# Optimization experiments

Measured on AMD Instinct MI355X. Metric: run time of the kernel, lower is better.

The kernel has to match this reference:

```python
import math
import jax, jax.numpy as jnp
from jax import lax

D_MODEL = 1024
BATCH = 2
SEQ = 8192
DEPTH = 4

N_MIXERS = 3
D_FF = 2816
LN_EPS = 1e-5
DEEPNORM_ALPHA = (2 * DEPTH) ** 0.25
DEEPNORM_BETA = (8 * DEPTH) ** -0.25
MACARON_WEIGHT = 0.5

SSM_EXPAND = 2
SSM_D_INNER = SSM_EXPAND * D_MODEL
SSM_HEAD_DIM = 64
SSM_HEADS = SSM_D_INNER // SSM_HEAD_DIM
SSM_GROUPS = 4
SSM_HEADS_PER_GROUP = SSM_HEADS // SSM_GROUPS
SSM_D_STATE = 128
SSM_CONV = 4
SSM_CHUNK = 256
SSM_CONV_DIM = SSM_D_INNER + 2 * SSM_GROUPS * SSM_D_STATE
SSM_IN_DIM = 2 * SSM_D_INNER + 2 * SSM_GROUPS * SSM_D_STATE + SSM_HEADS

ATT_HEAD_DIM = 64
FOX_HEADS = D_MODEL // ATT_HEAD_DIM
FOX_Q_BLOCK = 128
MOBA_HEADS = D_MODEL // ATT_HEAD_DIM
MOBA_BLOCK = 256
MOBA_TOPK = 3
MOBA_Q_BLOCK = 32

N_SSM_LAYERS = (DEPTH + 2) // 3
N_FOX_LAYERS = (DEPTH + 1) // 3
N_MOBA_LAYERS = DEPTH // 3


def layer_norm(x, g, b):
    xf = x.astype(jnp.float32)
    mu = jnp.mean(xf, -1, keepdims=True)
    var = jnp.mean(jnp.square(xf - mu), -1, keepdims=True)
    return ((xf - mu) * lax.rsqrt(var + LN_EPS) * g + b).astype(x.dtype)


def swiglu(x, w_gate, w_up, w_down):
    return (jax.nn.silu(x @ w_gate) * (x @ w_up)) @ w_down


def segsum(a):
    T = a.shape[-1]
    cs = jnp.cumsum(a, axis=-1)
    diff = cs[..., :, None] - cs[..., None, :]
    return jnp.where(jnp.tril(jnp.ones((T, T), dtype=bool)), diff, -jnp.inf)


def ssd_chunked(xdt, adt, b, c):
    Bsz, S, G, R, P = xdt.shape
    N = b.shape[-1]
    Q = SSM_CHUNK
    nc = -(-S // Q)
    pad = nc * Q - S
    padseq = lambda t: jnp.pad(t, [(0, 0), (0, pad)] + [(0, 0)] * (t.ndim - 2))
    xdt, adt, b, c = padseq(xdt), padseq(adt), padseq(b), padseq(c)
    xdt = xdt.reshape(Bsz, nc, Q, G, R, P)
    b = b.reshape(Bsz, nc, Q, G, N)
    c = c.reshape(Bsz, nc, Q, G, N)
    a_t = adt.reshape(Bsz, nc, Q, G, R).transpose(0, 1, 3, 4, 2)
    a_cs = jnp.cumsum(a_t, axis=-1)
    decay_in = jnp.exp(segsum(a_t))
    cb = jnp.einsum('bclgn,bcsgn->bcgls', c, b)
    m = cb[:, :, :, None] * decay_in
    y_diag = jnp.einsum('bcgrls,bcsgrp->bclgrp', m, xdt)
    decay_to_end = jnp.exp(a_cs[..., -1:] - a_cs).transpose(0, 1, 4, 2, 3)
    states = jnp.einsum('bcsgn,bcsgrp->bcgrpn', b, xdt * decay_to_end[..., None])
    states = jnp.concatenate([jnp.zeros_like(states[:, :1]), states], axis=1)
    a_last = jnp.pad(a_cs[..., -1].transpose(0, 2, 3, 1), [(0, 0), (0, 0), (0, 0), (1, 0)])
    chunk_decay = jnp.exp(segsum(a_last))
    states = jnp.einsum('bgrzc,bcgrpn->bzgrpn', chunk_decay, states)[:, :-1]
    decay_out = jnp.exp(a_cs).transpose(0, 1, 4, 2, 3)
    y_off = jnp.einsum('bclgn,bcgrpn->bclgrp', c, states) * decay_out[..., None]
    return (y_diag + y_off).reshape(Bsz, nc * Q, G, R, P)[:, :S]


def mamba2_mixer(x, w_in, conv_w, conv_b, dt_bias, a_log, d_skip, norm_w, w_out):
    Bsz, S, _ = x.shape
    G, R, P, N = SSM_GROUPS, SSM_HEADS_PER_GROUP, SSM_HEAD_DIM, SSM_D_STATE
    f32 = jnp.float32
    zxbcdt = x @ w_in
    z, xbc, dt = jnp.split(zxbcdt, [SSM_D_INNER, SSM_D_INNER + SSM_CONV_DIM], axis=-1)
    xbc = lax.conv_general_dilated(
        xbc, conv_w[:, None, :], window_strides=(1,), padding=[(SSM_CONV - 1, 0)],
        dimension_numbers=('NWC', 'WIO', 'NWC'), feature_group_count=SSM_CONV_DIM) + conv_b
    xbc = jax.nn.silu(xbc)
    xs, b_ssm, c_ssm = jnp.split(xbc, [SSM_D_INNER, SSM_D_INNER + G * N], axis=-1)
    dt = jax.nn.softplus(dt.astype(f32) + dt_bias.astype(f32))
    a = -jnp.exp(a_log.astype(f32))
    xh = xs.astype(f32).reshape(Bsz, S, G, R, P)
    bg = b_ssm.astype(f32).reshape(Bsz, S, G, N)
    cg = c_ssm.astype(f32).reshape(Bsz, S, G, N)
    y = ssd_chunked(xh * dt.reshape(Bsz, S, G, R)[..., None], (dt * a).reshape(Bsz, S, G, R), bg, cg)
    y = y + xh * d_skip.astype(f32).reshape(G, R)[:, :, None]
    y = y.reshape(Bsz, S, SSM_D_INNER) * jax.nn.silu(z.astype(f32))
    yg = y.reshape(Bsz, S, G, SSM_D_INNER // G)
    yg = yg * lax.rsqrt(jnp.mean(jnp.square(yg), -1, keepdims=True) + LN_EPS)
    y = yg.reshape(Bsz, S, SSM_D_INNER) * norm_w
    return y.astype(x.dtype) @ w_out


def fox_attention(x, w_in, b_f, w_out):
    Bsz, S, _ = x.shape
    H, Dh, QB = FOX_HEADS, ATT_HEAD_DIM, FOX_Q_BLOCK
    f32 = jnp.float32
    proj = x @ w_in
    q, k, v, f_logit = jnp.split(proj, [H * Dh, 2 * H * Dh, 3 * H * Dh], axis=-1)
    to_heads = lambda t: t.reshape(Bsz, S, H, Dh).transpose(0, 2, 1, 3).astype(f32)
    q, k, v = to_heads(q), to_heads(k), to_heads(v)
    log_f = jax.nn.log_sigmoid(f_logit.astype(f32) + b_f.astype(f32))
    cum = jnp.cumsum(log_f, axis=1).transpose(0, 2, 1)
    scale = Dh ** -0.5
    kpos = jnp.arange(S)

    def block(i):
        start = i * QB
        qb = lax.dynamic_slice_in_dim(q, start, QB, axis=2)
        cq = lax.dynamic_slice_in_dim(cum, start, QB, axis=2)
        logits = jnp.einsum('bhqd,bhkd->bhqk', qb, k) * scale + (cq[..., :, None] - cum[..., None, :])
        qpos = start + jnp.arange(QB)
        logits = jnp.where(kpos[None, :] <= qpos[:, None], logits, -jnp.inf)
        p = jax.nn.softmax(logits, axis=-1)
        return jnp.einsum('bhqk,bhkd->bhqd', p, v)

    o = lax.map(block, jnp.arange(S // QB))
    o = o.transpose(1, 0, 3, 2, 4).reshape(Bsz, S, H * Dh)
    return o.astype(x.dtype) @ w_out


def moba_attention(x, w_in, w_out):
    Bsz, S, _ = x.shape
    H, Dh, L, QB = MOBA_HEADS, ATT_HEAD_DIM, MOBA_BLOCK, MOBA_Q_BLOCK
    f32 = jnp.float32
    proj = x @ w_in
    q, k, v = jnp.split(proj, [H * Dh, 2 * H * Dh], axis=-1)
    to_heads = lambda t: t.reshape(Bsz, S, H, Dh).transpose(0, 2, 1, 3).astype(f32)
    q, k, v = to_heads(q), to_heads(k), to_heads(v)
    nb = -(-S // L)
    pad = nb * L - S
    k_blk = jnp.pad(k, [(0, 0), (0, 0), (0, pad), (0, 0)]).reshape(Bsz, H, nb, L, Dh)
    v_blk = jnp.pad(v, [(0, 0), (0, 0), (0, pad), (0, 0)]).reshape(Bsz, H, nb, L, Dh)
    k_mean = jnp.mean(k_blk, axis=3)
    k_sel_n = min(MOBA_TOPK, nb)
    scale = Dh ** -0.5
    bi = jnp.arange(Bsz)[:, None, None, None]
    hi = jnp.arange(H)[None, :, None, None]
    blk_ids = jnp.arange(nb)

    def chunk(i):
        start = i * QB
        own = start // L
        qc = lax.dynamic_slice_in_dim(q, start, QB, axis=2)
        gate = jnp.einsum('bhqd,bhnd->bhqn', qc, k_mean)
        gate = jnp.where(blk_ids < own, gate, -jnp.inf)
        _, idx = lax.top_k(gate, k_sel_n)
        valid = jnp.arange(k_sel_n) < own
        k_sel = k_blk[bi, hi, idx]
        v_sel = v_blk[bi, hi, idx]
        s_past = jnp.einsum('bhqd,bhqnld->bhqnl', qc, k_sel) * scale
        s_past = jnp.where(valid[:, None], s_past, -jnp.inf).reshape(Bsz, H, QB, k_sel_n * L)
        k_own = lax.dynamic_index_in_dim(k_blk, own, axis=2, keepdims=False)
        v_own = lax.dynamic_index_in_dim(v_blk, own, axis=2, keepdims=False)
        s_own = jnp.einsum('bhqd,bhld->bhql', qc, k_own) * scale
        qpos = start + jnp.arange(QB)
        kpos = own * L + jnp.arange(L)
        s_own = jnp.where(kpos[None, :] <= qpos[:, None], s_own, -jnp.inf)
        p = jax.nn.softmax(jnp.concatenate([s_past, s_own], axis=-1), axis=-1)
        o = jnp.einsum('bhqm,bhqmd->bhqd', p[..., :k_sel_n * L], v_sel.reshape(Bsz, H, QB, k_sel_n * L, Dh))
        return o + jnp.einsum('bhql,bhld->bhqd', p[..., k_sel_n * L:], v_own)

    o = lax.map(chunk, jnp.arange(S // QB))
    o = o.transpose(1, 0, 3, 2, 4).reshape(Bsz, S, H * Dh)
    return o.astype(x.dtype) @ w_out


def setup_inputs(seed: int = 0) -> dict:
    key = jax.random.key(seed)
    ks = jax.random.split(key, 20)
    f32 = jnp.float32
    nrm = lambda k, shape, s: jax.random.normal(k, shape, f32) * s
    x = nrm(ks[0], (BATCH, SEQ, D_MODEL), 1.0)
    ffn_w_gate = nrm(ks[1], (DEPTH, 2, D_MODEL, D_FF), D_MODEL ** -0.5)
    ffn_w_up = nrm(ks[2], (DEPTH, 2, D_MODEL, D_FF), D_MODEL ** -0.5)
    ffn_w_down = nrm(ks[3], (DEPTH, 2, D_FF, D_MODEL), D_FF ** -0.5 * DEEPNORM_BETA)
    ln_g = 1.0 + nrm(ks[4], (DEPTH, 3, D_MODEL), 0.02)
    ln_b = nrm(ks[5], (DEPTH, 3, D_MODEL), 0.02)
    ssm_w_in = nrm(ks[6], (N_SSM_LAYERS, D_MODEL, SSM_IN_DIM), D_MODEL ** -0.5)
    ssm_conv_w = nrm(ks[7], (N_SSM_LAYERS, SSM_CONV, SSM_CONV_DIM), SSM_CONV ** -0.5)
    ssm_conv_b = nrm(ks[8], (N_SSM_LAYERS, SSM_CONV_DIM), 0.02)
    dt0 = jnp.exp(jax.random.uniform(ks[9], (N_SSM_LAYERS, SSM_HEADS), f32, math.log(1e-3), math.log(1e-1)))
    ssm_dt_bias = dt0 + jnp.log(-jnp.expm1(-dt0))
    ssm_a_log = jnp.log(jax.random.uniform(ks[10], (N_SSM_LAYERS, SSM_HEADS), f32, 1.0, 16.0))
    ssm_d = 1.0 + nrm(ks[11], (N_SSM_LAYERS, SSM_HEADS), 0.1)
    ssm_norm_w = 1.0 + nrm(ks[12], (N_SSM_LAYERS, SSM_D_INNER), 0.02)
    ssm_w_out = nrm(ks[13], (N_SSM_LAYERS, SSM_D_INNER, D_MODEL), SSM_D_INNER ** -0.5 * DEEPNORM_BETA)
    fox_w_in = nrm(ks[14], (N_FOX_LAYERS, D_MODEL, 3 * FOX_HEADS * ATT_HEAD_DIM + FOX_HEADS), D_MODEL ** -0.5)
    fox_b_f = jax.random.uniform(ks[15], (N_FOX_LAYERS, FOX_HEADS), f32, 1.0, 6.0)
    fox_w_out = nrm(ks[16], (N_FOX_LAYERS, FOX_HEADS * ATT_HEAD_DIM, D_MODEL), (FOX_HEADS * ATT_HEAD_DIM) ** -0.5 * DEEPNORM_BETA)
    moba_w_in = nrm(ks[17], (N_MOBA_LAYERS, D_MODEL, 3 * MOBA_HEADS * ATT_HEAD_DIM), D_MODEL ** -0.5)
    moba_w_out = nrm(ks[18], (N_MOBA_LAYERS, MOBA_HEADS * ATT_HEAD_DIM, D_MODEL), (MOBA_HEADS * ATT_HEAD_DIM) ** -0.5 * DEEPNORM_BETA)
    return {'x': x, 'ffn_w_gate': ffn_w_gate, 'ffn_w_up': ffn_w_up, 'ffn_w_down': ffn_w_down,
            'ln_g': ln_g, 'ln_b': ln_b,
            'ssm_w_in': ssm_w_in, 'ssm_conv_w': ssm_conv_w, 'ssm_conv_b': ssm_conv_b,
            'ssm_dt_bias': ssm_dt_bias, 'ssm_a_log': ssm_a_log, 'ssm_d': ssm_d,
            'ssm_norm_w': ssm_norm_w, 'ssm_w_out': ssm_w_out,
            'fox_w_in': fox_w_in, 'fox_b_f': fox_b_f, 'fox_w_out': fox_w_out,
            'moba_w_in': moba_w_in, 'moba_w_out': moba_w_out}


# ... rest of the reference not shown
```

## Files before the change

### kernel.hip

```cpp
#include <hip/hip_runtime.h>
#include <hip/hip_cooperative_groups.h>
#include <cstdio>
#include <cstdint>
namespace cg = cooperative_groups;
#ifndef MK_MULTI
#define MK_MULTI 0
#endif
namespace pg8 {
#define PG8_LAS __attribute__((address_space(3)))
typedef unsigned short bf16_t;
typedef short bf16x8 __attribute__((ext_vector_type(8)));
typedef float f32x4 __attribute__((ext_vector_type(4)));
typedef unsigned u32x4 __attribute__((ext_vector_type(4)));
constexpr int BM = 256, BK = 64, HALF = 128, HTB = HALF * BK * 2  , STAGE_BYTES = 8 * HTB, NXCD = 8, WGM = 8;

__host__ __device__ __forceinline__ int lds_byte(int r, int c) { const int st = (r >> 4) * 2 + (c >> 5), rr = r & 15, cc = c & 31, ob = rr * 64 + cc * 2; return st * 1024 + (ob ^ (((ob >> 9) & 1) << 5)); }
__host__ __device__ __forceinline__ void stage_rc(int b, int& R, int& C) { const int st = b / 1024, sb = b % 1024, swz = sb ^ (((sb >> 9) & 1) << 5); R = (st >> 1) * 16 + swz / 64; C = (st & 1) * 32 + (swz % 64) / 2; }
__host__ __device__ __forceinline__ int perm32(int rho) { const int n = rho >> 4, i = rho & 15; return 8 * (i >> 2) + 4 * n + (i & 3); }

struct Unit { int pm, pn; };
struct Gemm { const bf16_t* A; const bf16_t* Bt; int M, N, K; };

struct StaticOrder {
    int nM, nN, nwg, G, c;
// ... 325 lines not shown
    for (int i = 0; i < 32; ++i) {
        const int kk = 2 * i + (lane >> 5);
        float v = nn < N ? W[(size_t)(k0 + kk) * N + nn] : 0.f;
        if (kscale) v *= kscale[k0 + kk];
        scr[kk * 33 + (lane & 31)] = v;
    }
    asm volatile("s_waitcnt lgkmcnt(0)" ::: "memory");
    const int c = lane & 7;
#pragma unroll
    for (int j = 0; j < 4; ++j) {
        const int n = (lane >> 3) + 8 * j; const LAS float* s = scr + (8 * c) * 33 + n;
        u32x4 o; o.x = pk2(s[0 * 33], s[1 * 33]); o.y = pk2(s[2 * 33], s[3 * 33]); o.z = pk2(s[4 * 33], s[5 * 33]); o.w = pk2(s[6 * 33], s[7 * 33]);
        *(u32x4*)(WT + (size_t)(dst_row0 + n) * K + k0 + 8 * c) = o;
    }
    asm volatile("s_waitcnt lgkmcnt(0)" ::: "memory");
}
struct MatD { const float* W; int K, N; bf16* WT; int kind; const float* ks; };
__device__ __forceinline__ MatD get_mat(const Args& a, int L, int mi) {
    MatD d; d.ks = nullptr; d.kind = 0;
    const int kind = L % 3, j = L / 3;
    unsigned char* ws = a.ws; asm volatile("" : "+s"(ws));
    if (mi < 6) {
        const int h = mi / 3, t = mi % 3; const size_t lo = (size_t)(L * 2 + h) * DM * DFF;
        if (t == 0) { d.W = a.wg + lo; d.K = DM; d.N = DFF; d.WT = (bf16*)(ws + (h ? WS_WGU1 : WS_WGU0)); d.kind = 1; }
        else if (t == 1) { d.W = a.wu + lo; d.K = DM; d.N = DFF; d.WT = (bf16*)(ws + (h ? WS_WGU1 : WS_WGU0)); d.kind = 2; }
        else { d.W = a.wd + lo; d.K = DFF; d.N = DM; d.WT = (bf16*)(ws + (h ? WS_WD1 : WS_WD0)); }
    } else if (mi == 6) {
        d.K = DM; d.WT = (bf16*)(ws + WS_WIN);
        if (kind == 0) { d.W = a.ssm_win + (size_t)j * DM * 5152; d.N = 5152; }
        else if (kind == 1) { d.W = a.fox_win + (size_t)j * DM * 3088; d.N = 3088; }
        else { d.W = a.moba_win + (size_t)j * DM * 3072; d.N = 3072; }
    } else {
        d.N = DM; d.WT = (bf16*)(ws + WS_WOUT);
        if (kind == 0) { d.W = a.ssm_wout + (size_t)j * 2048 * DM; d.K = 2048; d.ks = a.ssm_nw + j * 2048; }
        else if (kind == 1) { d.W = a.fox_wout + (size_t)j * DM * DM; d.K = DM; }
        else { d.W = a.moba_wout + (size_t)j * DM * DM; d.K = DM; }
    }
    return d;
}
__device__ __forceinline__ void convert_layer(const Args& a, int L, LAS unsigned char* lds, int gw, int NGW, int wid, int lane) {
    LAS float* scr = (LAS float*)(lds + wid * 8448);
    for (int mi = 0; mi < 8; ++mi) {
        const MatD d = get_mat(a, L, mi);
        const int nnb = (d.N + 31) / 32, cnt = (d.K / 64) * nnb;
        for (int it = gw; it < cnt; it += NGW) {
            const int kb = it / nnb, nb = it % nnb, n0 = nb * 32;
            const int dr = d.kind == 0 ? n0 : ((n0 >> 7) * 256 + (n0 & 127) + (d.kind == 2 ? 128 : 0));
            tr_item(d.W, d.K, d.N, d.WT, dr, d.ks, scr, kb * 64, n0, lane);
        }
    }
}

__device__ __forceinline__ void ln_pass(float* out, bf16* h16, const float* g, const float* bta, int gw, int NGW, int lane) {
    for (int row = gw; row < MTOK; row += NGW) {
        f32x4* xr = (f32x4*)(out + (size_t)row * DM) + lane;
        f32x4 v[4]; float s = 0.f;
#pragma unroll
        for (int j = 0; j < 4; ++j) { v[j] = xr[64 * j]; s += (v[j][0] + v[j][1]) + (v[j][2] + v[j][3]); }
        const float mean = wave_sum(s) * (1.f / DM); float s2 = 0.f;
#pragma unroll
        for (int j = 0; j < 4; ++j) { v[j] = v[j] - mean; s2 += (v[j][0] * v[j][0] + v[j][1] * v[j][1]) + (v[j][2] * v[j][2] + v[j][3] * v[j][3]); }
        const float rstd = 1.f / sqrtf(wave_sum(s2) * (1.f / DM) + LN_EPS);
        u32x2* o8 = (u32x2*)(h16 + (size_t)row * DM) + lane;
#pragma unroll
        for (int j = 0; j < 4; ++j) {
            const f32x4 gg = *((const f32x4*)g + lane + 64 * j), bb = *((const f32x4*)bta + lane + 64 * j);
            const f32x4 y = v[j] * rstd * gg + bb;
            xr[64 * j] = y;
            u32x2 p; p.x = pk2(y[0], y[1]); p.y = pk2(y[2], y[3]); o8[64 * j] = p;
        }
    }
}

__device__ __forceinline__ void conv_phase(const Args& a, int jj, int bid, int G, int tid, int wid, int lane) {
    unsigned char* ws = a.ws; asm volatile("" : "+s"(ws));
    const bf16* XBC = (const bf16*)(ws + WS_XBC);
    bf16* XT = (bf16*)(ws + WS_XT); bf16* BM = (bf16*)(ws + WS_BM); bf16* CMm = (bf16*)(ws + WS_CM); bf16* BT = (bf16*)(ws + WS_BT);
    const float* cw = a.ssm_cw + (size_t)jj * 4 * 3072; const float* cb = a.ssm_cb + (size_t)jj * 3072;
    for (int u = bid; u < 1536; u += G) {
        const int slab = u % 6, tt = (u / 6) % 128, b = u / 768;
        const int cp = tid & 255, tg = tid >> 8, ch = slab * 512 + 2 * cp, t0 = tt * 64 + tg * 32;
        float w0[4], w1[4];
#pragma unroll
        for (int k = 0; k < 4; ++k) { w0[k] = cw[k * 3072 + ch]; w1[k] = cw[k * 3072 + ch + 1]; }
        const float b0 = cb[ch], b1 = cb[ch + 1];
        const unsigned* src = (const unsigned*)(XBC + (size_t)(b * SEQ) * 3072 + ch);
        float xa[3], xb[3];
#pragma unroll
        for (int k = 0; k < 3; ++k) { const int t = t0 - 3 + k; unsigned v = 0u; if (t >= 0) v = src[(size_t)t * 1536]; xa[k] = bflo(v); xb[k] = bfhi(v); }
#pragma unroll
        for (int i8 = 0; i8 < 4; ++i8) {
            unsigned oa[4], ob[4];
#pragma unroll
            for (int i = 0; i < 8; ++i) {
                const int t = t0 + i8 * 8 + i;
                const unsigned v = src[(size_t)t * 1536];
                const float ca = bflo(v), cbv = bfhi(v);
                float ya = b0 + w0[0] * xa[0] + w0[1] * xa[1] + w0[2] * xa[2] + w0[3] * ca;
                float yb = b1 + w1[0] * xb[0] + w1[1] * xb[1] + w1[2] * xb[2] + w1[3] * cbv;
                xa[0] = xa[1]; xa[1] = xa[2]; xa[2] = ca; xb[0] = xb[1]; xb[1] = xb[2]; xb[2] = cbv;
                ya = siluf(ya); yb = siluf(yb);
                const unsigned pr = pk2(ya, yb);
                if (slab == 4) *(unsigned*)(BM + (size_t)(b * SEQ + t) * 512 + (ch - 2048)) = pr;
                if (slab == 5) *(unsigned*)(CMm + (size_t)(b * SEQ + t) * 512 + (ch - 2560)) = pr;
                if (i & 1) { oa[i >> 1] = (oa[i >> 1] & 0xffffu) | (pr << 16); ob[i >> 1] = (ob[i >> 1] & 0xffffu) | (pr & 0xffff0000u); }
                else { oa[i >> 1] = pr & 0xffffu; ob[i >> 1] = pr >> 16; }
            }
            const int ts = t0 + i8 * 8;
            if (slab < 4) {
                bf16* d = XT + (size_t)ch * SEQ + (size_t)b * 2048 * SEQ + ts;
                *(u32x4*)d = (u32x4){oa[0], oa[1], oa[2], oa[3]};
                *(u32x4*)(d + SEQ) = (u32x4){ob[0], ob[1], ob[2], ob[3]};
            } else if (slab == 4) {
                bf16* d = BT + (size_t)(b * 512 + (ch - 2048)) * SEQ + ts;
                *(u32x4*)d = (u32x4){oa[0], oa[1], oa[2], oa[3]};
                *(u32x4*)(d + SEQ) = (u32x4){ob[0], ob[1], ob[2], ob[3]};
            }
        }
    }
    const float* DT = (const float*)(ws + WS_DT); float* ACS = (float*)(ws + WS_ACS);
    for (int seg = bid * 8 + wid; seg < 2048; seg += G * 8) {
        const int b = seg >> 10, h = (seg >> 5) & 31, c = seg & 31;
        const float A = -__expf(a.ssm_alog[jj * 32 + h]);
        const size_t off = (size_t)(b * 32 + h) * SEQ + c * 256 + 4 * lane;
        f32x4 d = *(const f32x4*)(DT + off);
        f32x4 p; p[0] = d[0] * A; p[1] = p[0] + d[1] * A; p[2] = p[1] + d[2] * A; p[3] = p[2] + d[3] * A;
        float tot = p[3];
#pragma unroll
        for (int o = 1; o < 64; o <<= 1) { const float t = __shfl_up(tot, o); if (lane >= o) tot += t; }
        const float ex = tot - p[3];
        *(f32x4*)(ACS + off) = p + ex;
    }
}

__device__ __forceinline__ void ssd_diag_phase(const Args& a, int jj, LAS unsigned char* lds, int bid, int G, int tid, int wid, int lane) {
    unsigned char* ws = a.ws; asm volatile("" : "+s"(ws));
    const bf16* BM = (const bf16*)(ws + WS_BM); const bf16* CMm = (const bf16*)(ws + WS_CM); const bf16* XT = (const bf16*)(ws + WS_XT); const bf16* BT = (const bf16*)(ws + WS_BT);
    const float* DT = (const float*)(ws + WS_DT); const float* ACS = (const float*)(ws + WS_ACS);
    float* ST = (float*)(ws + WS_ST); unsigned* YD = (unsigned*)(ws + WS_YD);
    constexpr int L_BM = 0, L_XT = 69632, L_ACS = 103424, L_DT = 104448, L_WG = 105472;
    const int r32 = lane & 31, hi = lane >> 5;
    for (int u = bid; u < 2048; u += G) {
        const int b = u >> 10, c = (u >> 5) & 31, h = u & 31, g = h >> 3;
        __syncthreads();
#pragma unroll
        for (int k = 0; k < 8; ++k) {
            const int idx = tid + 512 * k, row = idx >> 4, pc = idx & 15;
            const u32x4 v = *(const u32x4*)(BM + (size_t)(b * SEQ + c * 256 + row) * 512 + g * 128 + pc * 8);
            *(LAS u32x4*)(lds + L_BM + row * 272 + pc * 16) = v;
        }
#pragma unroll
        for (int k = 0; k < 4; ++k) {
            const int idx = tid + 512 * k, row = idx >> 5, pc = idx & 31;
            const u32x4 v = *(const u32x4*)(XT + (size_t)((b * 32 + h) * 64 + row) * SEQ + c * 256 + pc * 8);
            *(LAS u32x4*)(lds + L_XT + row * 528 + pc * 16) = v;
        }
        if (tid < 256) {
            const size_t o = (size_t)(b * 32 + h) * SEQ + c * 256;
            const float ac = ACS[o + tid], dtv = DT[o + tid], al = ACS[o + 255];
            *(LAS float*)(lds + L_ACS + tid * 4) = ac * LOG2E;
            *(LAS float*)(lds + L_DT + tid * 4) = dtv;
            *(LAS float*)(lds + L_WG + tid * 4) = dtv * __expf(al - ac);
        }
        __syncthreads();
        const float Dh = a.ssm_d[jj * 32 + h];
        const int l = 32 * wid + r32;
        bf16x8 cf[8];
#pragma unroll
        for (int ks = 0; ks < 8; ++ks) cf[ks] = *(const bf16x8*)(CMm + (size_t)(b * SEQ + c * 256 + l) * 512 + g * 128 + 16 * ks + 8 * hi);
        const float acl = *(LAS float*)(lds + L_ACS + l * 4);
        f32x16 o[2]; o[0] = f32x16{}; o[1] = f32x16{};
        for (int j = 0; j <= wid; ++j) {
            f32x16 gt = f32x16{};
#pragma unroll
            for (int ks = 0; ks < 8; ++ks) {
                const bf16x8 bfr = *(LAS bf16x8*)(lds + L_BM + (32 * j + r32) * 272 + (16 * ks + 8 * hi) * 2);
                gt = __builtin_amdgcn_mfma_f32_32x32x16_bf16(bfr, cf[ks], gt, 0, 0, 0);
            }
            unsigned pw[8];
#pragma unroll
            for (int i = 0; i < 4; ++i) {
                const int sb = 32 * j + 8 * i + 4 * hi;
                const f32x4 a4 = *(LAS f32x4*)(lds + L_ACS + sb * 4), d4 = *(LAS f32x4*)(lds + L_DT + sb * 4);
                float pv[4];
#pragma unroll
                for (int q = 0; q < 4; ++q) {
                    float val = gt[4 * i + q] * __builtin_amdgcn_exp2f(acl - a4[q]) * d4[q];
                    if (j == wid) { const int s = sb + q; val = (s <= l) ? val : 0.f; if (s == l) val += Dh; }
                    pv[q] = val;
                }
                pw[2 * i] = pk2(pv[0], pv[1]); pw[2 * i + 1] = pk2(pv[2], pv[3]);
            }
#pragma unroll
            for (int ks = 0; ks < 2; ++ks) {
                const bf16x8 pf = __builtin_bit_cast(bf16x8, (u32x4){pw[4 * ks], pw[4 * ks + 1], pw[4 * ks + 2], pw[4 * ks + 3]});
#pragma unroll
                for (int d0 = 0; d0 < 2; ++d0) {
                    const LAS unsigned char* xp = lds + L_XT + (32 * d0 + r32) * 528 + (32 * j + 16 * ks + 4 * hi) * 2;
                    const u32x2 xa = *(const LAS u32x2*)xp, xb = *(const LAS u32x2*)(xp + 16);
                    const bf16x8 xf = __builtin_bit_cast(bf16x8, (u32x4){xa.x, xa.y, xb.x, xb.y});
                    o[d0] = __builtin_amdgcn_mfma_f32_32x32x16_bf16(xf, pf, o[d0], 0, 0, 0);
                }
            }
        }
        {
            unsigned* yd = YD + ((size_t)u * 8 + wid) * 1024 + lane;
#pragma unroll
            for (int d0 = 0; d0 < 2; ++d0)
#pragma unroll
                for (int r = 0; r < 16; r += 2) yd[(d0 * 8 + (r >> 1)) * 64] = pk2(o[d0][r], o[d0][r + 1]);
        }
        {
            const int pt = wid & 1, nt = wid >> 1;
            f32x16 st = f32x16{};
            const bf16* bp = BT + (size_t)((b * 4 + g) * 128 + 32 * nt + r32) * SEQ + c * 256 + 8 * hi;
#pragma unroll 4
            for (int ks = 0; ks < 16; ++ks) {
                const u32x4 xr = *(LAS u32x4*)(lds + L_XT + (32 * pt + r32) * 528 + (16 * ks + 8 * hi) * 2);
                const f32x4 wa = *(LAS f32x4*)(lds + L_WG + (16 * ks + 8 * hi) * 4), wb = *(LAS f32x4*)(lds + L_WG + (16 * ks + 8 * hi + 4) * 4);
                u32x4 xs;
                xs.x = pk2(bflo(xr.x) * wa[0], bfhi(xr.x) * wa[1]); xs.y = pk2(bflo(xr.y) * wa[2], bfhi(xr.y) * wa[3]);
                xs.z = pk2(bflo(xr.z) * wb[0], bfhi(xr.z) * wb[1]); xs.w = pk2(bflo(xr.w) * wb[2], bfhi(xr.w) * wb[3]);
                const bf16x8 bfr = *(const bf16x8*)(bp + 16 * ks);
                st = __builtin_amdgcn_mfma_f32_32x32x16_bf16(__builtin_bit_cast(bf16x8, xs), bfr, st, 0, 0, 0);
            }
            float* sp = ST + (size_t)u * 8192 + 32 * nt + r32;
#pragma unroll
            for (int r = 0; r < 16; ++r) sp[(32 * pt + crow(r, hi)) * 128] = st[r];
        }
    }
}

__device__ __forceinline__ void ssd_scan_phase(const Args& a, int bid, int G, int tid) {
    unsigned char* ws = a.ws; asm volatile("" : "+s"(ws));
    const float* ST = (const float*)(ws + WS_ST); bf16* SIN = (bf16*)(ws + WS_SIN); const float* ACS = (const float*)(ws + WS_ACS);
    for (int gt = bid * 512 + tid; gt < 131072; gt += G * 512) {
        const int b = gt >> 16, h = (gt >> 11) & 31, q4 = gt & 2047;
        f32x4 v[32];
#pragma unroll
        for (int c = 0; c < 32; ++c) v[c] = *(const f32x4*)(ST + ((size_t)((b * 32 + c) * 32 + h)) * 8192 + q4 * 4);
        f32x4 run = (f32x4){0.f, 0.f, 0.f, 0.f};
#pragma unroll
        for (int c = 0; c < 32; ++c) {
            u32x2 p; p.x = pk2(run[0], run[1]); p.y = pk2(run[2], run[3]);
            *(u32x2*)(SIN + ((size_t)((b * 32 + c) * 32 + h)) * 8192 + q4 * 4) = p;
            const float dec = __expf(ACS[(size_t)(b * 32 + h) * SEQ + c * 256 + 255]);
            run = run * dec + v[c];
        }
    }
}

__device__ __forceinline__ void ssd_out_phase(const Args& a, int bid, int G, int tid, int wid, int lane) {
    unsigned char* ws = a.ws; asm volatile("" : "+s"(ws));
    const bf16* CMm = (const bf16*)(ws + WS_CM); const bf16* SIN = (const bf16*)(ws + WS_SIN); const bf16* Z = (const bf16*)(ws + WS_Z);
    const unsigned* YD = (const unsigned*)(ws + WS_YD); const float* ACS = (const float*)(ws + WS_ACS); bf16* Y = (bf16*)(ws + WS_Y);
    const int r32 = lane & 31, hi = lane >> 5;
    for (int u = bid; u < 256; u += G) {
        const int b = u >> 7, c = (u >> 2) & 31, g = u & 3;
        const int l = 32 * wid + r32; const size_t row = (size_t)b * SEQ + c * 256 + l;
        bf16x8 cf[8];
#pragma unroll
        for (int ks = 0; ks < 8; ++ks) cf[ks] = *(const bf16x8*)(CMm + row * 512 + g * 128 + 16 * ks + 8 * hi);
        float ssq = 0.f;
        for (int rr = 0; rr < 8; ++rr) {
            const int h = 8 * g + rr; const int uu = (b * 32 + c) * 32 + h;
            const float dec = __expf(ACS[(size_t)(b * 32 + h) * SEQ + c * 256 + l]);
            f32x16 o[2]; o[0] = f32x16{}; o[1] = f32x16{};
#pragma unroll
            for (int d0 = 0; d0 < 2; ++d0)
#pragma unroll
                for (int ks = 0; ks < 8; ++ks) {
                    const bf16x8 sa = *(const bf16x8*)(SIN + (size_t)uu * 8192 + (32 * d0 + r32) * 128 + 16 * ks + 8 * hi);
                    o[d0] = __builtin_amdgcn_mfma_f32_32x32x16_bf16(sa, cf[ks], o[d0], 0, 0, 0);
                }
            const unsigned* yd = YD + ((size_t)uu * 8 + wid) * 1024 + lane;
#pragma unroll
            for (int d0 = 0; d0 < 2; ++d0)
#pragma unroll
                for (int i = 0; i < 4; ++i) {
                    const int col = 64 * h + 32 * d0 + 8 * i + 4 * hi;
                    const u32x2 z2 = *(const u32x2*)(Z + row * 2048 + col);
                    const unsigned y01 = yd[(d0 * 8 + 2 * i) * 64], y23 = yd[(d0 * 8 + 2 * i + 1) * 64];
                    const float y0 = (o[d0][4 * i] * dec + bflo(y01)) * siluf(bflo(z2.x));
                    const float y1 = (o[d0][4 * i + 1] * dec + bfhi(y01)) * siluf(bfhi(z2.x));
                    const float y2 = (o[d0][4 * i + 2] * dec + bflo(y23)) * siluf(bflo(z2.y));
                    const float y3 = (o[d0][4 * i + 3] * dec + bfhi(y23)) * siluf(bfhi(z2.y));
                    ssq += (y0 * y0 + y1 * y1) + (y2 * y2 + y3 * y3);
                    u32x2 p; p.x = pk2(y0, y1); p.y = pk2(y2, y3);
                    *(u32x2*)(Y + row * 2048 + col) = p;
                }
        }
        ssq += __shfl_xor(ssq, 32);
        const float rstd = 1.f / sqrtf(ssq * (1.f / 512.f) + LN_EPS);
        asm volatile("s_waitcnt vmcnt(0)" ::: "memory");
        for (int rr = 0; rr < 8; ++rr) {
#pragma unroll
            for (int d0 = 0; d0 < 2; ++d0)
#pragma unroll
                for (int i = 0; i < 4; ++i) {
                    const int col = 64 * (8 * g + rr) + 32 * d0 + 8 * i + 4 * hi;
                    u32x2* yp = (u32x2*)(Y + row * 2048 + col);
                    const u32x2 v = *yp; u32x2 p;
                    p.x = pk2(bflo(v.x) * rstd, bfhi(v.x) * rstd); p.y = pk2(bflo(v.y) * rstd, bfhi(v.y) * rstd);
                    *yp = p;
                }
        }
    }
}

__device__ __forceinline__ void fox_cum_phase(const Args& a, LAS unsigned char* lds, int bid, int G, int tid, int wid, int lane) {
    unsigned char* ws = a.ws; asm volatile("" : "+s"(ws));
    const float* LF = (const float*)(ws + WS_LF); float* CUM = (float*)(ws + WS_CUM);
    LAS float* wt = (LAS float*)lds;
    for (int sq = bid; sq < 32; sq += G) {
        __syncthreads();
        const float* src = LF + (size_t)sq * SEQ + tid * 16;
        f32x4 v[4]; float run = 0.f;
#pragma unroll
        for (int k = 0; k < 4; ++k) { v[k] = *(const f32x4*)(src + 4 * k);
#pragma unroll
            for (int q = 0; q < 4; ++q) { run += v[k][q]; v[k][q] = run; } }
        float tot = run;
#pragma unroll
        for (int o = 1; o < 64; o <<= 1) { const float t = __shfl_up(tot, o); if (lane >= o) tot += t; }
        if (lane == 63) wt[wid] = tot;
        __syncthreads();
        float base = tot - run;
        for (int w = 0; w < wid; ++w) base += wt[w];
        float* dst = CUM + (size_t)sq * SEQ + tid * 16;
#pragma unroll
        for (int k = 0; k < 4; ++k) *(f32x4*)(dst + 4 * k) = (v[k] + base) * LOG2E;
    }
}
__device__ __forceinline__ void moba_kmean_phase(const Args& a, int bid, int G, int tid) {
    unsigned char* ws = a.ws; asm volatile("" : "+s"(ws));
    const bf16* K = (const bf16*)(ws + WS_K); float* KM = (float*)(ws + WS_KM);
    for (int u = bid; u < 64; u += G) {
        const int b = u >> 5, j = u & 31;
        const unsigned* src = (const unsigned*)(K + (size_t)(b * SEQ + j * 256) * DM) + tid;
        float s0 = 0.f, s1 = 0.f;
#pragma unroll 8
        for (int r = 0; r < 256; ++r) { const unsigned v = src[(size_t)r * 512]; s0 += bflo(v); s1 += bfhi(v); }
        const int col = 2 * tid, h = col >> 6, d = col & 63;
        float* dst = KM + ((size_t)((b * 16 + h) * 32 + j)) * 64 + d;
        dst[0] = s0 * (1.f / 256.f); dst[1] = s1 * (1.f / 256.f);
    }
}

template <bool FOX>
__device__ __forceinline__ void attn_phase(const Args& a, LAS unsigned char* lds, int bid, int G, int tid, int wid, int lane) {
    unsigned char* ws = a.ws; asm volatile("" : "+s"(ws));
    const bf16* Q = (const bf16*)(ws + WS_Q); const bf16* K = (const bf16*)(ws + WS_K); const bf16* VT = (const bf16*)(ws + WS_VT);
    const float* CUM = (const float*)(ws + WS_CUM); const float* KM = (const float*)(ws + WS_KM); bf16* O = (bf16*)(ws + WS_O);
    constexpr int L_K = 0, L_V = 18432, L_CK = 36864, L_KM = 37376, L_UM = 45568, L_BL = 45584;
    const int r32 = lane & 31, hi = lane >> 5;
    const float NEG = -INFINITY;
    for (int ui = 0; ui < 4; ++ui) {
        const int v = bid + 0 * G;
// ... 238 lines not shown
    if (ph_hi - ph_lo > 1) xbar = xcd_barrier_post((unsigned*)(a_.ws + WS_CTL), (volatile LAS unsigned*)(lds + L_XBST));
    for (int ph = ph_lo; ph < ph_hi; ++ph) {
        int L = 0, op = OP_INIT, sub = 0;
        int phx = ph;
#ifdef PROBE_PH
        if (ph > PROBE_PH) phx = ph - 1;
#endif
        if (phx > 0) {
            int p = phx - 1;
            if (p >= 35) { L = 3; p -= 35; } else if (p >= 24) { L = 2; p -= 24; } else if (p >= 13) { L = 1; p -= 13; } else L = 0;
            const bool ssm = (L % 3) == 0;
            const int nmix = ssm ? 7 : 5;
            if (p < 3) { op = p == 0 ? OP_FFN_UP : p == 1 ? OP_FFN_DOWN : OP_LN; sub = 0; }
            else if (p < 3 + nmix) {
                const int q = p - 3;
                if (ssm) { op = q == 0 ? OP_SSM_IN : q == 1 ? OP_CONV : q == 2 ? OP_DIAG : q == 3 ? OP_SCAN : q == 4 ? OP_YOFF : q == 5 ? OP_MIX_OUT : OP_LN; }
                else { op = q == 0 ? OP_ATT_IN : q == 1 ? OP_AUX : q == 2 ? OP_ATTN : q == 3 ? OP_MIX_OUT : OP_LN; }
                sub = 1;
            } else { const int q = p - 3 - nmix; op = q == 0 ? OP_FFN_UP : q == 1 ? OP_FFN_DOWN : OP_LN; sub = (op == OP_LN) ? 2 : 1; }
        }
        const int kind = L % 3, jj = L / 3;
        {
        const __attribute__((address_space(4))) Args* ap = (const __attribute__((address_space(4))) Args*)__builtin_amdgcn_kernarg_segment_ptr();
        asm volatile("" : "+s"(ap));
#if defined(__HIP_DEVICE_COMPILE__)
        const Args a = *ap;
#else
        const Args a = a_;
#endif
        int tid = tid0, G = G0, bid = bid0; unsigned char* ws = a.ws;
        asm volatile("" : "+v"(tid)); asm volatile("" : "+s"(G), "+s"(bid), "+s"(ws));
        const int lane = tid & 63, wid = __builtin_amdgcn_readfirstlane(tid >> 6);
        const int gw = bid * 8 + wid, NGW = G * 8;
        const bool is_gemm = (op == OP_FFN_UP || op == OP_FFN_DOWN || op == OP_SSM_IN || op == OP_MIX_OUT || op == OP_ATT_IN);
        if (is_gemm) {
            pg8::Gemm g; Epi E; E.mode = 0; E.w = 1.f; E.out = a.out; E.ws = ws; E.bias = nullptr;
            g.M = MTOK; int kc = 0;
            if (op == OP_FFN_UP) { g.A = (const bf16*)(ws + WS_H16); g.Bt = (const bf16*)(ws + (sub ? WS_WGU1 : WS_WGU0)); g.N = 5632; E.mode = 0; }
            else if (op == OP_FFN_DOWN) { g.A = (const bf16*)(ws + WS_ACT); g.Bt = (const bf16*)(ws + (sub ? WS_WD1 : WS_WD0)); g.N = DM; kc = 1; E.mode = 1; E.w = 0.5f; }
            else if (op == OP_SSM_IN) { g.A = (const bf16*)(ws + WS_H16); g.Bt = (const bf16*)(ws + WS_WIN); g.N = 5376; E.mode = 2; E.bias = a.ssm_dtb + jj * 32; }
            else if (op == OP_ATT_IN) { g.A = (const bf16*)(ws + WS_H16); g.Bt = (const bf16*)(ws + WS_WIN); g.N = kind == 1 ? 3328 : 3072; E.mode = 3; E.bias = a.fox_bf + jj * 16; }
            else { g.Bt = (const bf16*)(ws + WS_WOUT); g.N = DM; E.mode = 1; E.w = 1.f;
                   if (kind == 0) { g.A = (const bf16*)(ws + WS_Y); kc = 2; } else { g.A = (const bf16*)(ws + WS_O); } }
            pg8::StaticOrder S; S.init(g.M, g.N, G, bid);
            if (kc == 0) { g.K = DM; pg8::gemm_phase<Epi, pg8::StaticOrder, true, true>(lds, g, S, E); }
            else { EpiRes E1; E1.w = E.w; E1.out = a.out; if (kc == 1) { g.K = DFF; pg8::gemm_phase<EpiRes, pg8::StaticOrder, true, true>(lds, g, S, E1); } else { g.K = 2048; pg8::gemm_phase<EpiRes, pg8::StaticOrder, true, true>(lds, g, S, E1); } }
        } else if (op == OP_INIT) {
            convert_layer(a, 0, lds, gw, NGW, wid, lane);
            const f32x4* xs = (const f32x4*)a.x; f32x4* od = (f32x4*)a.out; u32x2* hd = (u32x2*)(ws + WS_H16);
            for (int i = bid * 512 + tid; i < MTOK * DM / 4; i += G * 512) { const f32x4 v = xs[i]; od[i] = v; u32x2 p; p.x = pk2(v[0], v[1]); p.y = pk2(v[2], v[3]); hd[i] = p; }
        } else if (op == OP_LN) {
            ln_pass(a.out, (bf16*)(ws + WS_H16), a.lng + (size_t)(L * 3 + sub) * DM, a.lnb + (size_t)(L * 3 + sub) * DM, gw, NGW, lane);
            if (sub == 2 && L < 3) convert_layer(a, L + 1, lds, gw, NGW, wid, lane);
        } else if (op == OP_CONV) { conv_phase(a, jj, bid, G, tid, wid, lane);
        } else if (op == OP_DIAG) { ssd_diag_phase(a, jj, lds, bid, G, tid, wid, lane);
        } else if (op == OP_SCAN) { ssd_scan_phase(a, bid, G, tid);
        } else if (op == OP_YOFF) { ssd_out_phase(a, bid, G, tid, wid, lane);
        } else if (op == OP_AUX) { if (kind == 1) fox_cum_phase(a, lds, bid, G, tid, wid, lane); else moba_kmean_phase(a, bid, G, tid);
        } else if (op == OP_ATTN) { if (kind == 1) attn_phase<true>(a, lds, bid, G, tid, wid, lane); else attn_phase<false>(a, lds, bid, G, tid, wid, lane); }
        }
        if (ph + 1 < ph_hi) { if (ph == ph_lo) grid.sync(); else xcd_barrier(xbar); }
    }
}

extern "C" void kernel_launch(void* const* d_in, const int* in_sizes, int n_in, void* d_out, int out_size, void* d_ws, size_t ws_size, hipStream_t stream) {
    static int grid = 0;
    if (grid == 0) {
        if (n_in != 19 || out_size != MTOK * DM || ws_size < WS_END) { fprintf(stderr, "kernel_launch: unexpected shapes (n_in %d out %d ws %zu)\n", n_in, out_size, ws_size); grid = -1; return; }
        int dev = 0, cus = 0, per_cu = 0;
        hipGetDevice(&dev); hipDeviceGetAttribute(&cus, hipDeviceAttributeMultiprocessorCount, dev);
        if (hipFuncSetAttribute((const void*)fwd_mega, hipFuncAttributeMaxDynamicSharedMemorySize, LDS_BYTES) != hipSuccess) { fprintf(stderr, "kernel_launch: hipFuncSetAttribute failed\n"); grid = -1; return; }
        hipOccupancyMaxActiveBlocksPerMultiprocessor(&per_cu, (const void*)fwd_mega, 512, LDS_BYTES);
        (void)hipGetLastError();
        if (cus != 256 || per_cu < 1) fprintf(stderr, "kernel_launch: note: cus %d per_cu %d (built for 256 x 1)\n", cus, per_cu);
        grid = 256;
    }
    if (grid < 0) return;
    Args a{};
    a.x = (const float*)d_in[0]; a.wg = (const float*)d_in[1]; a.wu = (const float*)d_in[2]; a.wd = (const float*)d_in[3]; a.lng = (const float*)d_in[4]; a.lnb = (const float*)d_in[5];
    a.ssm_win = (const float*)d_in[6]; a.ssm_cw = (const float*)d_in[7]; a.ssm_cb = (const float*)d_in[8]; a.ssm_dtb = (const float*)d_in[9]; a.ssm_alog = (const float*)d_in[10];
    a.ssm_d = (const float*)d_in[11]; a.ssm_nw = (const float*)d_in[12]; a.ssm_wout = (const float*)d_in[13]; a.fox_win = (const float*)d_in[14]; a.fox_bf = (const float*)d_in[15];
    a.fox_wout = (const float*)d_in[16]; a.moba_win = (const float*)d_in[17]; a.moba_wout = (const float*)d_in[18];
    a.out = (float*)d_out; a.ws = (unsigned char*)d_ws;
    if (hipMemsetAsync((char*)d_ws + WS_CTL, 0, CTL_BYTES, stream) != hipSuccess) { fprintf(stderr, "kernel_launch: memset failed\n"); return; }
#if MK_MULTI
    for (int ph = 0; ph < N_PHASES; ++ph) { a.ph_lo = ph; a.ph_hi = ph + 1; hipLaunchKernelGGL(fwd_mega, dim3(grid), dim3(512), LDS_BYTES, stream, a); }
#else
    a.ph_lo = 0; a.ph_hi = N_PHASES;
    void* args[] = {&a};
    hipError_t e = hipLaunchCooperativeKernel((const void*)fwd_mega, dim3(grid), dim3(512), args, LDS_BYTES, stream);
    if (e != hipSuccess) fprintf(stderr, "cooperative launch failed: %s\n", hipGetErrorString(e));
#endif
}
```

Baseline: 6.591 ms.

## Prefetch loads and stage transposed stores through LDS in SSM phases

Several memory-bound phases are reworked. The layer-norm pass hoists gamma/beta loads and software-prefetches the next row. The conv phase batches all input loads into registers, then stages the transposed outputs in LDS so the global writes are coalesced 16-byte rows. The SSD diag phase preloads C and B fragments and load-balances the causal triangle by pairing waves (lt = wid or 11-wid). It also moves the state MFMA ahead of the diag loop. The output phase prefetches Z, S and YD, stages Z and Y tiles through LDS, and rescales Y with wide coalesced accesses. The cost is higher register pressure (35-entry and 16-fragment arrays) and extra LDS barriers.

```diff
diff --git a/kernel.hip b/kernel.hip
--- a/kernel.hip
+++ b/kernel.hip
@@ -401,11 +401,25 @@
 }
 
 __device__ __forceinline__ void ln_pass(float* out, bf16* h16, const float* g, const float* bta, int gw, int NGW, int lane) {
+    f32x4 gg[4], bb[4];
+#pragma unroll
+    for (int j = 0; j < 4; ++j) { gg[j] = *((const f32x4*)g + lane + 64 * j); bb[j] = *((const f32x4*)bta + lane + 64 * j); }
+    f32x4 nx[4];
+    if (gw < MTOK) {
+        const f32x4* xr0 = (const f32x4*)(out + (size_t)gw * DM) + lane;
+#pragma unroll
+        for (int j = 0; j < 4; ++j) nx[j] = xr0[64 * j];
+    }
     for (int row = gw; row < MTOK; row += NGW) {
         f32x4* xr = (f32x4*)(out + (size_t)row * DM) + lane;
         f32x4 v[4]; float s = 0.f;
 #pragma unroll
-        for (int j = 0; j < 4; ++j) { v[j] = xr[64 * j]; s += (v[j][0] + v[j][1]) + (v[j][2] + v[j][3]); }
+        for (int j = 0; j < 4; ++j) { v[j] = nx[j]; s += (v[j][0] + v[j][1]) + (v[j][2] + v[j][3]); }
+        if (row + NGW < MTOK) {
+            const f32x4* xn = (const f32x4*)(out + (size_t)(row + NGW) * DM) + lane;
+#pragma unroll
+            for (int j = 0; j < 4; ++j) nx[j] = xn[64 * j];
+        }
         const float mean = wave_sum(s) * (1.f / DM); float s2 = 0.f;
 #pragma unroll
         for (int j = 0; j < 4; ++j) { v[j] = v[j] - mean; s2 += (v[j][0] * v[j][0] + v[j][1] * v[j][1]) + (v[j][2] * v[j][2] + v[j][3] * v[j][3]); }
@@ -413,15 +427,14 @@
         u32x2* o8 = (u32x2*)(h16 + (size_t)row * DM) + lane;
 #pragma unroll
         for (int j = 0; j < 4; ++j) {
-            const f32x4 gg = *((const f32x4*)g + lane + 64 * j), bb = *((const f32x4*)bta + lane + 64 * j);
-            const f32x4 y = v[j] * rstd * gg + bb;
+            const f32x4 y = v[j] * rstd * gg[j] + bb[j];
             xr[64 * j] = y;
             u32x2 p; p.x = pk2(y[0], y[1]); p.y = pk2(y[2], y[3]); o8[64 * j] = p;
         }
     }
 }
 
-__device__ __forceinline__ void conv_phase(const Args& a, int jj, int bid, int G, int tid, int wid, int lane) {
+__device__ __forceinline__ void conv_phase(const Args& a, int jj, LAS unsigned char* lds, int bid, int G, int tid, int wid, int lane) {
     unsigned char* ws = a.ws; asm volatile("" : "+s"(ws));
     const bf16* XBC = (const bf16*)(ws + WS_XBC);
     bf16* XT = (bf16*)(ws + WS_XT); bf16* BM = (bf16*)(ws + WS_BM); bf16* CMm = (bf16*)(ws + WS_CM); bf16* BT = (bf16*)(ws + WS_BT);
@@ -434,16 +447,20 @@
         for (int k = 0; k < 4; ++k) { w0[k] = cw[k * 3072 + ch]; w1[k] = cw[k * 3072 + ch + 1]; }
         const float b0 = cb[ch], b1 = cb[ch + 1];
         const unsigned* src = (const unsigned*)(XBC + (size_t)(b * SEQ) * 3072 + ch);
+        unsigned rv[35];
+#pragma unroll
+        for (int k = 0; k < 35; ++k) { const int t = t0 - 3 + k; unsigned v = 0u; if (t >= 0) v = src[(size_t)t * 1536]; rv[k] = v; }
         float xa[3], xb[3];
 #pragma unroll
-        for (int k = 0; k < 3; ++k) { const int t = t0 - 3 + k; unsigned v = 0u; if (t >= 0) v = src[(size_t)t * 1536]; xa[k] = bflo(v); xb[k] = bfhi(v); }
+        for (int k = 0; k < 3; ++k) { xa[k] = bflo(rv[k]); xb[k] = bfhi(rv[k]); }
+        __syncthreads();
 #pragma unroll
         for (int i8 = 0; i8 < 4; ++i8) {
             unsigned oa[4], ob[4];
 #pragma unroll
             for (int i = 0; i < 8; ++i) {
                 const int t = t0 + i8 * 8 + i;
-                const unsigned v = src[(size_t)t * 1536];
+                const unsigned v = rv[3 + i8 * 8 + i];
                 const float ca = bflo(v), cbv = bfhi(v);
                 float ya = b0 + w0[0] * xa[0] + w0[1] * xa[1] + w0[2] * xa[2] + w0[3] * ca;
                 float yb = b1 + w1[0] * xb[0] + w1[1] * xb[1] + w1[2] * xb[2] + w1[3] * cbv;
@@ -455,15 +472,20 @@
                 if (i & 1) { oa[i >> 1] = (oa[i >> 1] & 0xffffu) | (pr << 16); ob[i >> 1] = (ob[i >> 1] & 0xffffu) | (pr & 0xffff0000u); }
                 else { oa[i >> 1] = pr & 0xffffu; ob[i >> 1] = pr >> 16; }
             }
-            const int ts = t0 + i8 * 8;
-            if (slab < 4) {
-                bf16* d = XT + (size_t)ch * SEQ + (size_t)b * 2048 * SEQ + ts;
-                *(u32x4*)d = (u32x4){oa[0], oa[1], oa[2], oa[3]};
-                *(u32x4*)(d + SEQ) = (u32x4){ob[0], ob[1], ob[2], ob[3]};
-            } else if (slab == 4) {
-                bf16* d = BT + (size_t)(b * 512 + (ch - 2048)) * SEQ + ts;
-                *(u32x4*)d = (u32x4){oa[0], oa[1], oa[2], oa[3]};
-                *(u32x4*)(d + SEQ) = (u32x4){ob[0], ob[1], ob[2], ob[3]};
+            if (slab < 5) {
+                LAS unsigned char* tp = lds + (2 * cp) * 144 + (tg * 32 + i8 * 8) * 2;
+                *(LAS u32x4*)tp = (u32x4){oa[0], oa[1], oa[2], oa[3]};
+                *(LAS u32x4*)(tp + 144) = (u32x4){ob[0], ob[1], ob[2], ob[3]};
+            }
+        }
+        __syncthreads();
+        if (slab < 5) {
+            bf16* dstb = (slab < 4) ? (XT + ((size_t)b * 2048 + slab * 512) * SEQ) : (BT + ((size_t)b * 512) * SEQ);
+#pragma unroll
+            for (int k = 0; k < 8; ++k) {
+                const int idx = lane + 64 * k, chl = 64 * wid + (idx >> 3), pc = idx & 7;
+                const u32x4 v = *(LAS u32x4*)(lds + chl * 144 + pc * 16);
+                *(u32x4*)(dstb + (size_t)chl * SEQ + tt * 64 + pc * 8) = v;
             }
         }
     }
@@ -491,6 +513,19 @@
     const int r32 = lane & 31, hi = lane >> 5;
     for (int u = bid; u < 2048; u += G) {
         const int b = u >> 10, c = (u >> 5) & 31, h = u & 31, g = h >> 3;
+        const int lt = wid < 4 ? wid : 11 - wid;
+        const float Dh = a.ssm_d[jj * 32 + h];
+        const int l = 32 * lt + r32;
+        bf16x8 cf[8];
+#pragma unroll
+        for (int ks = 0; ks < 8; ++ks) cf[ks] = *(const bf16x8*)(CMm + (size_t)(b * SEQ + c * 256 + l) * 512 + g * 128 + 16 * ks + 8 * hi);
+        const int pt = wid & 1, nt = wid >> 1;
+        bf16x8 btf[16];
+        {
+            const bf16* bp = BT + (size_t)((b * 4 + g) * 128 + 32 * nt + r32) * SEQ + c * 256 + 8 * hi;
+#pragma unroll
+            for (int ks = 0; ks < 16; ++ks) btf[ks] = *(const bf16x8*)(bp + 16 * ks);
+        }
         __syncthreads();
 #pragma unroll
         for (int k = 0; k < 8; ++k) {
@@ -512,14 +547,24 @@
             *(LAS float*)(lds + L_WG + tid * 4) = dtv * __expf(al - ac);
         }
         __syncthreads();
-        const float Dh = a.ssm_d[jj * 32 + h];
-        const int l = 32 * wid + r32;
-        bf16x8 cf[8];
-#pragma unroll
-        for (int ks = 0; ks < 8; ++ks) cf[ks] = *(const bf16x8*)(CMm + (size_t)(b * SEQ + c * 256 + l) * 512 + g * 128 + 16 * ks + 8 * hi);
+        {
+            f32x16 st = f32x16{};
+#pragma unroll
+            for (int ks = 0; ks < 16; ++ks) {
+                const u32x4 xr = *(LAS u32x4*)(lds + L_XT + (32 * pt + r32) * 528 + (16 * ks + 8 * hi) * 2);
+                const f32x4 wa = *(LAS f32x4*)(lds + L_WG + (16 * ks + 8 * hi) * 4), wb = *(LAS f32x4*)(lds + L_WG + (16 * ks + 8 * hi + 4) * 4);
+                u32x4 xs;
+                xs.x = pk2(bflo(xr.x) * wa[0], bfhi(xr.x) * wa[1]); xs.y = pk2(bflo(xr.y) * wa[2], bfhi(xr.y) * wa[3]);
+                xs.z = pk2(bflo(xr.z) * wb[0], bfhi(xr.z) * wb[1]); xs.w = pk2(bflo(xr.w) * wb[2], bfhi(xr.w) * wb[3]);
+                st = __builtin_amdgcn_mfma_f32_32x32x16_bf16(__builtin_bit_cast(bf16x8, xs), btf[ks], st, 0, 0, 0);
+            }
+            float* sp = ST + (size_t)u * 8192 + 32 * nt + r32;
+#pragma unroll
+            for (int r = 0; r < 16; ++r) sp[(32 * pt + crow(r, hi)) * 128] = st[r];
+        }
         const float acl = *(LAS float*)(lds + L_ACS + l * 4);
         f32x16 o[2]; o[0] = f32x16{}; o[1] = f32x16{};
-        for (int j = 0; j <= wid; ++j) {
+        for (int j = 0; j <= lt; ++j) {
             f32x16 gt = f32x16{};
 #pragma unroll
             for (int ks = 0; ks < 8; ++ks) {
@@ -535,7 +580,7 @@
 #pragma unroll
                 for (int q = 0; q < 4; ++q) {
                     float val = gt[4 * i + q] * __builtin_amdgcn_exp2f(acl - a4[q]) * d4[q];
-                    if (j == wid) { const int s = sb + q; val = (s <= l) ? val : 0.f; if (s == l) val += Dh; }
+                    if (j == lt) { const int s = sb + q; val = (s <= l) ? val : 0.f; if (s == l) val += Dh; }
                     pv[q] = val;
                 }
                 pw[2 * i] = pk2(pv[0], pv[1]); pw[2 * i + 1] = pk2(pv[2], pv[3]);
@@ -553,29 +598,11 @@
             }
         }
         {
-            unsigned* yd = YD + ((size_t)u * 8 + wid) * 1024 + lane;
+            unsigned* yd = YD + ((size_t)u * 8 + lt) * 1024 + lane;
 #pragma unroll
             for (int d0 = 0; d0 < 2; ++d0)
 #pragma unroll
                 for (int r = 0; r < 16; r += 2) yd[(d0 * 8 + (r >> 1)) * 64] = pk2(o[d0][r], o[d0][r + 1]);
-        }
-        {
-            const int pt = wid & 1, nt = wid >> 1;
-            f32x16 st = f32x16{};
-            const bf16* bp = BT + (size_t)((b * 4 + g) * 128 + 32 * nt + r32) * SEQ + c * 256 + 8 * hi;
-#pragma unroll 4
-            for (int ks = 0; ks < 16; ++ks) {
-                const u32x4 xr = *(LAS u32x4*)(lds + L_XT + (32 * pt + r32) * 528 + (16 * ks + 8 * hi) * 2);
-                const f32x4 wa = *(LAS f32x4*)(lds + L_WG + (16 * ks + 8 * hi) * 4), wb = *(LAS f32x4*)(lds + L_WG + (16 * ks + 8 * hi + 4) * 4);
-                u32x4 xs;
-                xs.x = pk2(bflo(xr.x) * wa[0], bfhi(xr.x) * wa[1]); xs.y = pk2(bflo(xr.y) * wa[2], bfhi(xr.y) * wa[3]);
-                xs.z = pk2(bflo(xr.z) * wb[0], bfhi(xr.z) * wb[1]); xs.w = pk2(bflo(xr.w) * wb[2], bfhi(xr.w) * wb[3]);
-                const bf16x8 bfr = *(const bf16x8*)(bp + 16 * ks);
-                st = __builtin_amdgcn_mfma_f32_32x32x16_bf16(__builtin_bit_cast(bf16x8, xs), bfr, st, 0, 0, 0);
-            }
-            float* sp = ST + (size_t)u * 8192 + 32 * nt + r32;
-#pragma unroll
-            for (int r = 0; r < 16; ++r) sp[(32 * pt + crow(r, hi)) * 128] = st[r];
         }
     }
 }
@@ -599,60 +626,76 @@
     }
 }
 
-__device__ __forceinline__ void ssd_out_phase(const Args& a, int bid, int G, int tid, int wid, int lane) {
+__device__ __forceinline__ void ssd_out_phase(const Args& a, LAS unsigned char* lds, int bid, int G, int tid, int wid, int lane) {
     unsigned char* ws = a.ws; asm volatile("" : "+s"(ws));
     const bf16* CMm = (const bf16*)(ws + WS_CM); const bf16* SIN = (const bf16*)(ws + WS_SIN); const bf16* Z = (const bf16*)(ws + WS_Z);
     const unsigned* YD = (const unsigned*)(ws + WS_YD); const float* ACS = (const float*)(ws + WS_ACS); bf16* Y = (bf16*)(ws + WS_Y);
     const int r32 = lane & 31, hi = lane >> 5;
+    LAS unsigned char* tz = lds + wid * 8704; LAS unsigned char* ty = tz + 4352;
     for (int u = bid; u < 256; u += G) {
         const int b = u >> 7, c = (u >> 2) & 31, g = u & 3;
-        const int l = 32 * wid + r32; const size_t row = (size_t)b * SEQ + c * 256 + l;
+        const int l = 32 * wid + r32; const size_t rowb = (size_t)b * SEQ + c * 256 + 32 * wid; const size_t row = rowb + r32;
         bf16x8 cf[8];
 #pragma unroll
         for (int ks = 0; ks < 8; ++ks) cf[ks] = *(const bf16x8*)(CMm + row * 512 + g * 128 + 16 * ks + 8 * hi);
         float ssq = 0.f;
         for (int rr = 0; rr < 8; ++rr) {
             const int h = 8 * g + rr; const int uu = (b * 32 + c) * 32 + h;
+            u32x4 zr[4];
+#pragma unroll
+            for (int k = 0; k < 4; ++k) { const int idx = lane + 64 * k, rw = idx >> 3, pc = idx & 7;
+                zr[k] = *(const u32x4*)(Z + (rowb + rw) * 2048 + 64 * h + pc * 8); }
+            bf16x8 sa[16];
+#pragma unroll
+            for (int d0 = 0; d0 < 2; ++d0)
+#pragma unroll
+                for (int ks = 0; ks < 8; ++ks) sa[d0 * 8 + ks] = *(const bf16x8*)(SIN + (size_t)uu * 8192 + (32 * d0 + r32) * 128 + 16 * ks + 8 * hi);
+            asm volatile("" ::: "memory");
+            const unsigned* yd = YD + ((size_t)uu * 8 + wid) * 1024 + lane;
+            unsigned ydv[16];
+#pragma unroll
+            for (int k = 0; k < 16; ++k) ydv[k] = yd[k * 64];
             const float dec = __expf(ACS[(size_t)(b * 32 + h) * SEQ + c * 256 + l]);
+#pragma unroll
+            for (int k = 0; k < 4; ++k) { const int idx = lane + 64 * k, rw = idx >> 3, pc = idx & 7; *(LAS u32x4*)(tz + rw * 136 + pc * 16) = zr[k]; }
             f32x16 o[2]; o[0] = f32x16{}; o[1] = f32x16{};
 #pragma unroll
             for (int d0 = 0; d0 < 2; ++d0)
 #pragma unroll
-                for (int ks = 0; ks < 8; ++ks) {
-                    const bf16x8 sa = *(const bf16x8*)(SIN + (size_t)uu * 8192 + (32 * d0 + r32) * 128 + 16 * ks + 8 * hi);
-                    o[d0] = __builtin_amdgcn_mfma_f32_32x32x16_bf16(sa, cf[ks], o[d0], 0, 0, 0);
-                }
-            const unsigned* yd = YD + ((size_t)uu * 8 + wid) * 1024 + lane;
+                for (int ks = 0; ks < 8; ++ks) o[d0] = __builtin_amdgcn_mfma_f32_32x32x16_bf16(sa[d0 * 8 + ks], cf[ks], o[d0], 0, 0, 0);
+            asm volatile("s_waitcnt lgkmcnt(0)" ::: "memory");
 #pragma unroll
             for (int d0 = 0; d0 < 2; ++d0)
 #pragma unroll
                 for (int i = 0; i < 4; ++i) {
-                    const int col = 64 * h + 32 * d0 + 8 * i + 4 * hi;
-                    const u32x2 z2 = *(const u32x2*)(Z + row * 2048 + col);
-                    const unsigned y01 = yd[(d0 * 8 + 2 * i) * 64], y23 = yd[(d0 * 8 + 2 * i + 1) * 64];
+                    const int cl = 32 * d0 + 8 * i + 4 * hi;
+                    const u32x2 z2 = *(LAS u32x2*)(tz + r32 * 136 + cl * 2);
+                    const unsigned y01 = ydv[d0 * 8 + 2 * i], y23 = ydv[d0 * 8 + 2 * i + 1];
                     const float y0 = (o[d0][4 * i] * dec + bflo(y01)) * siluf(bflo(z2.x));
                     const float y1 = (o[d0][4 * i + 1] * dec + bfhi(y01)) * siluf(bfhi(z2.x));
                     const float y2 = (o[d0][4 * i + 2] * dec + bflo(y23)) * siluf(bflo(z2.y));
                     const float y3 = (o[d0][4 * i + 3] * dec + bfhi(y23)) * siluf(bfhi(z2.y));
                     ssq += (y0 * y0 + y1 * y1) + (y2 * y2 + y3 * y3);
                     u32x2 p; p.x = pk2(y0, y1); p.y = pk2(y2, y3);
-                    *(u32x2*)(Y + row * 2048 + col) = p;
+                    *(LAS u32x2*)(ty + r32 * 136 + cl * 2) = p;
                 }
+            asm volatile("s_waitcnt lgkmcnt(0)" ::: "memory");
+#pragma unroll
+            for (int k = 0; k < 4; ++k) { const int idx = lane + 64 * k, rw = idx >> 3, pc = idx & 7;
+                *(u32x4*)(Y + (rowb + rw) * 2048 + 64 * h + pc * 8) = *(LAS u32x4*)(ty + rw * 136 + pc * 16); }
+            asm volatile("s_waitcnt lgkmcnt(0)" ::: "memory");
         }
         ssq += __shfl_xor(ssq, 32);
         const float rstd = 1.f / sqrtf(ssq * (1.f / 512.f) + LN_EPS);
         asm volatile("s_waitcnt vmcnt(0)" ::: "memory");
-        for (int rr = 0; rr < 8; ++rr) {
-#pragma unroll
-            for (int d0 = 0; d0 < 2; ++d0)
-#pragma unroll
-                for (int i = 0; i < 4; ++i) {
-                    const int col = 64 * (8 * g + rr) + 32 * d0 + 8 * i + 4 * hi;
-                    u32x2* yp = (u32x2*)(Y + row * 2048 + col);
-                    const u32x2 v = *yp; u32x2 p;
-                    p.x = pk2(bflo(v.x) * rstd, bfhi(v.x) * rstd); p.y = pk2(bflo(v.y) * rstd, bfhi(v.y) * rstd);
-                    *yp = p;
-                }
+#pragma unroll 8
+        for (int rw = 0; rw < 32; ++rw) {
+            const float rs = __shfl(rstd, rw);
+            u32x4* yp = (u32x4*)(Y + (rowb + rw) * 2048 + 512 * g) + lane;
+            const u32x4 v = *yp; u32x4 p;
+            p.x = pk2(bflo(v.x) * rs, bfhi(v.x) * rs); p.y = pk2(bflo(v.y) * rs, bfhi(v.y) * rs);
+            p.z = pk2(bflo(v.z) * rs, bfhi(v.z) * rs); p.w = pk2(bflo(v.w) * rs, bfhi(v.w) * rs);
+            *yp = p;
         }
     }
 }
@@ -997,10 +1040,10 @@
         } else if (op == OP_LN) {
             ln_pass(a.out, (bf16*)(ws + WS_H16), a.lng + (size_t)(L * 3 + sub) * DM, a.lnb + (size_t)(L * 3 + sub) * DM, gw, NGW, lane);
             if (sub == 2 && L < 3) convert_layer(a, L + 1, lds, gw, NGW, wid, lane);
-        } else if (op == OP_CONV) { conv_phase(a, jj, bid, G, tid, wid, lane);
+        } else if (op == OP_CONV) { conv_phase(a, jj, lds, bid, G, tid, wid, lane);
         } else if (op == OP_DIAG) { ssd_diag_phase(a, jj, lds, bid, G, tid, wid, lane);
         } else if (op == OP_SCAN) { ssd_scan_phase(a, bid, G, tid);
-        } else if (op == OP_YOFF) { ssd_out_phase(a, bid, G, tid, wid, lane);
+        } else if (op == OP_YOFF) { ssd_out_phase(a, lds, bid, G, tid, wid, lane);
         } else if (op == OP_AUX) { if (kind == 1) fox_cum_phase(a, lds, bid, G, tid, wid, lane); else moba_kmean_phase(a, bid, G, tid);
         } else if (op == OP_ATTN) { if (kind == 1) attn_phase<true>(a, lds, bid, G, tid, wid, lane); else attn_phase<false>(a, lds, bid, G, tid, wid, lane); }
         }
```

Result: faster. 6.155 ms (-6.6%).
